# Kernel optimization log

Hardware: AMD Instinct MI355X
Metric: run time of the kernel (lower is better)

Reference implementation:

```python
import math
import jax, jax.numpy as jnp
from jax import lax
import numpy as np


D_MODEL = 1024
BATCH = 2
SEQ = 8192
DEPTH = 4

GRID_W = 64
CTX_LEN = 256
EPS = 1e-6

DN_H = 4
DN_DK = 128
DN_DV = 128
SHORT_CONV = 3
GLA_H = 4
GLA_DK = 64
GLA_DV = 128
GLA_RANK = 16
GLA_TAU = 16.0
CHUNK = 64
REC_SIZES = (DN_H * DN_DK, DN_H * DN_DK, DN_H * DN_DV, DN_H * DN_DV, 2 * DN_H, 2 * DN_H,
             GLA_H * GLA_DK, GLA_H * GLA_DK, GLA_H * GLA_DV, GLA_H * GLA_DV, 2 * GLA_RANK)
REC_IN = sum(REC_SIZES)
REC_MIX = DN_H * DN_DV + GLA_H * GLA_DV

ATT_H = 8
ATT_KVH = 2
ATT_G = ATT_H // ATT_KVH
ATT_HD = 128
ATT_QKV = (ATT_H + 2 * ATT_KVH) * ATT_HD
Q_BLOCK = 128
ROPE_THETA = 10000.0
ROPE_PAIRS = ATT_HD // 4

D_FF = 2816
FFN_CONV = 3


def _rms(x):
    xf = x.astype(jnp.float32)
    return (xf * lax.rsqrt(jnp.mean(xf * xf, axis=-1, keepdims=True) + EPS)).astype(x.dtype)


def _l2n(x):
    return x * lax.rsqrt(jnp.sum(x * x, axis=-1, keepdims=True) + EPS)


def _modulate(h, shift, scale):
    return h * (1.0 + scale) + shift


def _ada(cond, w, b):
    m = (jax.nn.silu(cond) @ w + b)[:, None, :]
    return jnp.split(m, 6, axis=-1)


def _dwconv(x, w):
    K = w.shape[0]
    p = K // 2
    T = x.shape[1]
    xp = jnp.pad(x, ((0, 0), (p, p), (0, 0)))
    out = xp[:, 0:T] * w[0]
    for i in range(1, K):
        out = out + xp[:, i:i + T] * w[i]
    return out


def _heads(a, n_heads):
    B, T, _ = a.shape
    return jnp.swapaxes(a.reshape(B, T, n_heads, -1), 1, 2)


def _tokens(a):
    B, H, T, hd = a.shape
    return jnp.swapaxes(a, 1, 2).reshape(B, T, H * hd)


def _identity(a):
    return a


def _reverse(a):
    return jnp.flip(a, axis=2)


def _delta_chunked(q, k, v, g, beta, s0):
    B, H, T, _ = q.shape
    dv = v.shape[-1]
    n = T // CHUNK
    q, k, v = (a.reshape(B, H, n, CHUNK, a.shape[-1]) for a in (q, k, v))
    g, beta = (a.reshape(B, H, n, CHUNK) for a in (g, beta))
    G = jnp.cumsum(g, axis=-1)
    incl = jnp.tril(jnp.ones((CHUNK, CHUNK), bool))
    decay = jnp.exp(jnp.where(incl, G[..., :, None] - G[..., None, :], -jnp.inf))
    kb = k * beta[..., None]
    A = jnp.tril(jnp.einsum('bhnid,bhnjd->bhnij', kb, k) * decay, -1)
    eye = jnp.eye(CHUNK, dtype=q.dtype)
    tinv = lax.linalg.triangular_solve(eye + A, jnp.broadcast_to(eye, A.shape),
                                       left_side=True, lower=True, unit_diagonal=True)
    u = tinv @ (v * beta[..., None])
    w = tinv @ (kb * jnp.exp(G)[..., None])
    intra = jnp.einsum('bhnid,bhnjd->bhnij', q, k) * decay
    q_dec = q * jnp.exp(G)[..., None]
    k_dec = k * jnp.exp(G[..., -1:] - G)[..., None]
    g_last = jnp.exp(G[..., -1])

    def step(S, xs):
        qd, kd, w_c, u_c, a_c, gl = xs
        v_new = u_c - w_c @ S
        o = qd @ S + a_c @ v_new
        return S * gl[..., None, None] + jnp.swapaxes(kd, -1, -2) @ v_new, o

    xs = tuple(jnp.moveaxis(a, 2, 0) for a in (q_dec, k_dec, w, u, intra, g_last))
    S, o = lax.scan(step, s0, xs)
    return jnp.moveaxis(o, 0, 2).reshape(B, H, T, dv), S


def _gla_chunked(q, k, v, log_a, s0):
    B, H, T, _ = q.shape
    dv = v.shape[-1]
    n = T // CHUNK
    q, k, v, log_a = (a.reshape(B, H, n, CHUNK, a.shape[-1]) for a in (q, k, v, log_a))
    b = jnp.cumsum(log_a, axis=3)
    b_mid = b[:, :, :, CHUNK // 2:CHUNK // 2 + 1]
    att = jnp.tril(jnp.einsum('bhnid,bhnjd->bhnij', q * jnp.exp(b - b_mid), k * jnp.exp(b_mid - b)))
    o_intra = att @ v
    q_inter = q * jnp.exp(b)
    k_state = k * jnp.exp(b[..., -1:, :] - b)
    a_last = jnp.exp(b[..., -1, :])

    def step(S, xs):
        qd, kd, vc, al = xs
        o = qd @ S
        return S * al[..., :, None] + jnp.swapaxes(kd, -1, -2) @ vc, o

    xs = tuple(jnp.moveaxis(a, 2, 0) for a in (q_inter, k_state, v, a_last))
    S, o_inter = lax.scan(step, s0, xs)
    o = o_intra + jnp.moveaxis(o_inter, 0, 2)
    return o.reshape(B, H, T, dv), S


def _bidir_scan(scan_fn, shared_c, dir_c, shared_l, dir_l, state_shape):
    out_c = 0.0
    out_l = 0.0
    for d in range(2):
        f = _identity if d == 0 else _reverse
        args_c = [f(a) for a in shared_c] + [f(a[d]) for a in dir_c]
        args_l = [f(a) for a in shared_l] + [f(a[d]) for a in dir_l]
        o_c, s_c = scan_fn(*args_c, jnp.zeros(state_shape, jnp.float32))
        o_l, _ = scan_fn(*args_l, s_c)
        out_c = out_c + f(o_c)
        out_l = out_l + f(o_l)
    return out_c, out_l


def _recurrent_mixer(h_c, h_l, w_in, conv_w, a_log, dt_bias, dn_norm, gla_w2, gla_b2, gla_norm, w_out):
    offs = np.cumsum(REC_SIZES)[:-1].tolist()
    f32 = jnp.float32

    def prep(h):
        B, T, _ = h.shape
        dq, dk, dv, dz, da, db, gq, gk, gv, gr, gg = jnp.split(h @ w_in, offs, axis=-1)
        qkv = jax.nn.silu(_dwconv(jnp.concatenate([dq, dk, dv], axis=-1), conv_w)).astype(f32)
        dq, dk, dv = jnp.split(qkv, [DN_H * DN_DK, 2 * DN_H * DN_DK], axis=-1)
        dq = _l2n(_heads(dq, DN_H)) * DN_DK ** -0.5
        dk = _l2n(_heads(dk, DN_H))
        dv = _heads(dv, DN_H)
        g = -jnp.exp(a_log) * jax.nn.softplus(da.astype(f32).reshape(B, T, 2, DN_H) + dt_bias)
        beta = jax.nn.sigmoid(db.astype(f32).reshape(B, T, 2, DN_H))
        g = jnp.transpose(g, (2, 0, 3, 1))
        beta = jnp.transpose(beta, (2, 0, 3, 1))
        gq = _heads(gq.astype(f32), GLA_H) * GLA_DK ** -0.5
        gk = _heads(gk.astype(f32), GLA_H)
        gv = _heads(gv.astype(f32), GLA_H)
        la = jnp.einsum('btdr,drk->dbtk', gg.astype(f32).reshape(B, T, 2, GLA_RANK), gla_w2) + gla_b2[:, None, None, :]
        la = jax.nn.log_sigmoid(la) / GLA_TAU
        la = jnp.transpose(la.reshape(2, B, T, GLA_H, GLA_DK), (0, 1, 3, 2, 4))
        return (dq, dk, dv), (g, beta), (gq, gk, gv), (la,), _heads(dz, DN_H), _heads(gr, GLA_H)

    dn_sc, dn_dc, gla_sc, gla_dc, z_c, r_c = prep(h_c)
    dn_sl, dn_dl, gla_sl, gla_dl, z_l, r_l = prep(h_l)
    B = h_l.shape[0]
    dn_c, dn_l = _bidir_scan(_delta_chunked, dn_sc, dn_dc, dn_sl, dn_dl, (B, DN_H, DN_DK, DN_DV))
    gla_c, gla_l = _bidir_scan(_gla_chunked, gla_sc, gla_dc, gla_sl, gla_dl, (B, GLA_H, GLA_DK, GLA_DV))

    def merge(dn, gla, z, r, dtype):
        dn = _rms(dn) * dn_norm * jax.nn.silu(z)
        gla = _rms(gla) * gla_norm * jax.nn.silu(r)
        return jnp.concatenate([_tokens(dn), _tokens(gla)], axis=-1).astype(dtype) @ w_out

    return merge(dn_c, gla_c, z_c, r_c, h_c.dtype), merge(dn_l, gla_l, z_l, r_l, h_l.dtype)


def _rope_half(x, ang):
    x1, x2 = jnp.split(x.astype(jnp.float32), 2, axis=-1)
    cos = jnp.cos(ang)[:, None, :]
    sin = jnp.sin(ang)[:, None, :]
    return jnp.concatenate([x1 * cos - x2 * sin, x1 * sin + x2 * cos], axis=-1)


def _rope2d(x, ang_row, ang_col):
    xr, xc = jnp.split(x, 2, axis=-1)
    return jnp.concatenate([_rope_half(xr, ang_row), _rope_half(xc, ang_col)], axis=-1).astype(x.dtype)


def _attend(q, k, v):
    s = jnp.einsum('bqkgd,bskd->bkgqs', q.astype(jnp.float32), k.astype(jnp.float32)) * ATT_HD ** -0.5
    p = jax.nn.softmax(s, axis=-1)
    return jnp.einsum('bkgqs,bskd->bqkgd', p.astype(v.dtype), v)


def _attention_mixer(h_c, h_l, w_qkv, q_norm, k_norm, w_out, ang_row, ang_col, need_ctx):
    def prep(h, rotary):
        B, T, _ = h.shape
        q, k, v = jnp.split(h @ w_qkv, [ATT_H * ATT_HD, (ATT_H + ATT_KVH) * ATT_HD], axis=-1)
        q = _rms(q.reshape(B, T, ATT_H, ATT_HD)) * q_norm
        k = _rms(k.reshape(B, T, ATT_KVH, ATT_HD)) * k_norm
        if rotary:
            q = _rope2d(q, ang_row, ang_col)
            k = _rope2d(k, ang_row, ang_col)
        return q.reshape(B, T, ATT_KVH, ATT_G, ATT_HD), k, v.reshape(B, T, ATT_KVH, ATT_HD)

    qc, kc, vc = prep(h_c, False)
    ql, kl, vl = prep(h_l, True)
    keys = jnp.concatenate([kc, kl], axis=1)
    vals = jnp.concatenate([vc, vl], axis=1)
    B, T, _ = h_l.shape
    nb = T // Q_BLOCK
    qb = jnp.moveaxis(ql.reshape(B, nb, Q_BLOCK, ATT_KVH, ATT_G, ATT_HD), 1, 0)
    ol = lax.map(lambda qblk: _attend(qblk, keys, vals), qb)
    ol = jnp.moveaxis(ol, 0, 1).reshape(B, T, ATT_H * ATT_HD) @ w_out
    if need_ctx:
        oc = _attend(qc, kc, vc).reshape(B, h_c.shape[1], ATT_H * ATT_HD) @ w_out
    else:
        oc = None
    return oc, ol


def _conv_ffn(h, w_up, conv_w, w_down):
    gate, val = jnp.split(h @ w_up, 2, axis=-1)
    gate = _dwconv(gate, conv_w)
    return (jax.nn.silu(gate) * val) @ w_down


def setup_inputs(seed: int = 0) -> dict:
    key = jax.random.key(seed)
    ks = iter(jax.random.split(key, 32))
    f32 = jnp.float32

    def nrm(shape, scale):
        return jax.random.normal(next(ks), shape, f32) * scale

    def gain(shape):
        return 1.0 + nrm(shape, 0.02)

    NE = (DEPTH + 1) // 2
    NO = DEPTH // 2
    dt = jnp.exp(jax.random.uniform(next(ks), (NE, 2, DN_H), f32, math.log(1e-3), math.log(1e-1)))
    return {
        'x': nrm((BATCH, SEQ, D_MODEL), 1.0),
        'c': nrm((BATCH, D_MODEL), 1.0),
        'ctx': nrm((BATCH, CTX_LEN, D_MODEL), 1.0),
        'c_ctx': nrm((D_MODEL,), 1.0),
        'mod_w': nrm((DEPTH, D_MODEL, 6 * D_MODEL), 0.5 * D_MODEL ** -0.5),
        'mod_b': nrm((DEPTH, 6 * D_MODEL), 0.02),
        'rec_w_in': nrm((NE, D_MODEL, REC_IN), D_MODEL ** -0.5),
        'rec_conv': nrm((NE, SHORT_CONV, 2 * DN_H * DN_DK + DN_H * DN_DV), 0.5),
        'dn_a_log': jnp.log(jax.random.uniform(next(ks), (NE, 2, DN_H), f32, 1.0, 16.0)),
        'dn_dt_bias': dt + jnp.log(-jnp.expm1(-dt)),
        'dn_norm': gain((NE, DN_DV)),
        'gla_w2': nrm((NE, 2, GLA_RANK, GLA_H * GLA_DK), GLA_RANK ** -0.5),
        'gla_b2': nrm((NE, 2, GLA_H * GLA_DK), 0.1),
        'gla_norm': gain((NE, GLA_DV)),
        'rec_w_out': nrm((NE, REC_MIX, D_MODEL), REC_MIX ** -0.5),
        'att_w_qkv': nrm((NO, D_MODEL, ATT_QKV), D_MODEL ** -0.5),
        'att_q_norm': gain((NO, ATT_HD)),
        'att_k_norm': gain((NO, ATT_HD)),
        'att_w_out': nrm((NO, ATT_H * ATT_HD, D_MODEL), (ATT_H * ATT_HD) ** -0.5),
        'ffn_w_up': nrm((DEPTH, D_MODEL, 2 * D_FF), D_MODEL ** -0.5),
        'ffn_conv': nrm((DEPTH, FFN_CONV, D_FF), 0.5),
        'ffn_w_down': nrm((DEPTH, D_FF, D_MODEL), D_FF ** -0.5),
        'final_norm': gain((D_MODEL,)),
    }


def reference(x, c, ctx, c_ctx, mod_w, mod_b, rec_w_in, rec_conv, dn_a_log, dn_dt_bias, dn_norm,
              gla_w2, gla_b2, gla_norm, rec_w_out, att_w_qkv, att_q_norm, att_k_norm, att_w_out,
              ffn_w_up, ffn_conv, ffn_w_down, final_norm):
# ... rest of the reference not shown
```

## Files before the change

kernel.hip:

```cpp
#include <hip/hip_runtime.h>
#include <hip/hip_cooperative_groups.h>
#include <cstdio>
#include <cstdint>
namespace cg = cooperative_groups;

#ifndef MK_COOP
#define MK_COOP 1
#endif

typedef unsigned short bf16_t;
typedef short bf16x8 __attribute__((ext_vector_type(8)));
typedef short s16x4 __attribute__((ext_vector_type(4)));
typedef float f32x16 __attribute__((ext_vector_type(16)));
typedef float f32x8 __attribute__((ext_vector_type(8)));
typedef float f32x4 __attribute__((ext_vector_type(4)));
typedef unsigned u32x4 __attribute__((ext_vector_type(4)));
#define DI __device__ __forceinline__
#define LBAR() do { asm volatile("s_waitcnt lgkmcnt(0)" ::: "memory"); __builtin_amdgcn_s_barrier(); asm volatile("" ::: "memory"); } while (0)
#define MFMA32(a, b, c) __builtin_amdgcn_mfma_f32_32x32x16_bf16((a), (b), (c), 0, 0, 0)

constexpr int DM = 1024, TB = 8448, CTXL = 256, LAT = 8192, MROWS = 2 * TB;
constexpr int NCH = 132;
constexpr int DFF = 2816;
constexpr int NREC = 3840;
// ... 87 lines not shown
    const unsigned G = gridDim.x * gridDim.y * gridDim.z;
    unsigned sum, cnt, mine, sp = 0u;
    for (;;) {
        sum = 0u; cnt = 0u; mine = 0u;
#pragma unroll
        for (unsigned j = 0; j < 16; ++j) { const unsigned c = xb_ld(&bar[XB_XCNT(j)]); sum += c; cnt += (c > 0u) ? 1u : 0u; mine = (j == x) ? c : mine; }
        if (sum == G) break;
        __builtin_amdgcn_s_sleep(1);
        if ((++sp & 255u) == 0u) { if (xb_ld(&bar[XB_TMO])) break; if (sp > XB_SPIN_CAP) { atomicAdd(&bar[XB_TMO], 1u); break; } }
    }
    nloc = mine > 0u ? mine : 1u; nx = cnt > 0u ? cnt : 1u;
}
DI void xcd_barrier(const XcdBarrier& b) {
    asm volatile("s_waitcnt vmcnt(0)" ::: "memory");
    __syncthreads();
    if (threadIdx.x == 0) {
        unsigned* bar = b.bar;
        __builtin_amdgcn_s_waitcnt(0);
        unsigned nloc = b.st[0], nx = b.st[1];
        if (nloc == 0u) { xcd_barrier_complete(bar, b.x, nloc, nx); b.st[0] = nloc; b.st[1] = nx; }
        const unsigned old = xb_add(&bar[XB_XSUB(b.x)], 1u);
        const unsigned gen = old / nloc;
        if (old + 1u == (gen + 1u) * nloc) {
            __builtin_amdgcn_fence(__ATOMIC_RELEASE, "agent");
            asm volatile("s_waitcnt vmcnt(0)" ::: "memory");
            const unsigned og = xb_add(&bar[XB_TOP], 1u);
            const unsigned tg = og / nx;
            if (og + 1u == (tg + 1u) * nx) xb_add(&bar[XB_TOPGEN], 1u);
            else XB_SPIN(xb_ld(&bar[XB_TOPGEN]) == tg, bar);
            __builtin_amdgcn_fence(__ATOMIC_ACQUIRE, "agent");
            xb_add(&bar[XB_XGEN(b.x)], 1u);
            asm volatile("s_waitcnt vmcnt(0)" ::: "memory");
        } else {
            XB_SPIN(xb_ld(&bar[XB_XGEN(b.x)]) == gen, bar);
            __builtin_amdgcn_fence(__ATOMIC_ACQUIRE, "agent");
            asm volatile("s_waitcnt vmcnt(0)" ::: "memory");
        }
    }
    __syncthreads();
}

__device__ __forceinline__ void ph_init(const P& p, char* lds) {
  const int tid = TIDX();
  float* sc = (float*)lds;
  float* red = sc + 3072;
  for (int i = tid; i < 3072; i += 512) { const int r = i >> 10, k = i & 1023; const float v = r < 2 ? p.c[r * 1024 + k] : p.c_ctx[k]; sc[i] = siluf(v); }
  __syncthreads();
  float* mods = (float*)(p.ws + OFF_MODS);
  for (int job = BIDX(); job < 192; job += GDIM()) {
    const int col = job * 128 + (tid & 127), kq = tid >> 7;
    const int L = col / 6144, cl = col - L * 6144;
    const float* w = p.mod_w + ((size_t)L * 1024 + kq * 256) * 6144 + cl;
    float a0 = 0.f, a1 = 0.f, a2 = 0.f;
#pragma unroll 8
    for (int k = 0; k < 256; ++k) { const float wv = w[(size_t)k * 6144]; const int kk = kq * 256 + k; a0 += sc[kk] * wv; a1 += sc[1024 + kk] * wv; a2 += sc[2048 + kk] * wv; }
    red[(kq * 3 + 0) * 128 + (tid & 127)] = a0; red[(kq * 3 + 1) * 128 + (tid & 127)] = a1; red[(kq * 3 + 2) * 128 + (tid & 127)] = a2;
    __syncthreads();
    if (tid < 384) { const int r = tid >> 7, cc = tid & 127; const int c2 = job * 128 + cc; const int L2 = c2 / 6144, cl2 = c2 - L2 * 6144;
      const float s = red[(0 * 3 + r) * 128 + cc] + red[(1 * 3 + r) * 128 + cc] + red[(2 * 3 + r) * 128 + cc] + red[(3 * 3 + r) * 128 + cc] + p.mod_b[L2 * 6144 + cl2];
      mods[((size_t)L2 * 3 + r) * 6144 + cl2] = s; }
    __syncthreads();
  }
  f32x4* xr = (f32x4*)(p.ws + OFF_XRES);
  for (size_t i = (size_t)BIDX() * 512 + tid; i < (size_t)MROWS * 256; i += (size_t)GDIM() * 512) {
    const int R = (int)(i >> 8), c4 = (int)(i & 255); const int b = R >= TB ? 1 : 0, pp = R - b * TB;
    const float* src = pp < CTXL ? p.ctx + ((size_t)b * CTXL + pp) * 1024 : p.x + ((size_t)b * LAT + (pp - CTXL)) * 1024;
    xr[i] = *(const f32x4*)(src + c4 * 4);
  }
}

DI int rec_src_col(int n) { if (n < 2048) return n; if (n < 3584) return n + 16; if (n < 3600) return 2048 + (n - 3584); if (n < 3632) return n; return -1; }
__device__ __forceinline__ void cvt_weight(const float* __restrict__ W, bf16_t* __restrict__ Wt, int K, int Nsrc, int Npad, bool perm, int skipb) {
  const size_t items = (size_t)Npad * (K >> 3);
  const int bid = BIDX() - skipb, nb = GDIM() - skipb;
  if (bid < 0) return;
  for (size_t it = (size_t)bid * 512 + TIDX(); it < items; it += (size_t)nb * 512) {
    const int n = (int)(it % Npad), kb = (int)(it / Npad);
    const int s = perm ? rec_src_col(n) : n;
    float v[8];
#pragma unroll
    for (int j = 0; j < 8; ++j) v[j] = s >= 0 ? W[(size_t)(kb * 8 + j) * Nsrc + s] : 0.f;
    u32x4 w = {cvtpk(v[0], v[1]), cvtpk(v[2], v[3]), cvtpk(v[4], v[5]), cvtpk(v[6], v[7])};
    *(u32x4*)(Wt + (size_t)n * K + kb * 8) = w;
  }
}

__device__ __forceinline__ void ph_norm(const P& p, int L, int which, int mode, int skipb) {
  const int tid = TIDX(), wid = tid >> 6, lane = tid & 63, l16 = lane & 15, sub = lane >> 4;
  const float* xr = (const float*)(p.ws + OFF_XRES);
  bf16_t* hb = (bf16_t*)(p.ws + OFF_HBF);
  const float* mods = (const float*)(p.ws + OFF_MODS) + (size_t)L * 3 * 6144;
  const int bid = BIDX() - skipb, nb = GDIM() - skipb;
  if (bid < 0) return;
  const int nquads = mode == 0 ? MROWS / 4 : (mode == 1 ? 2 * LAT / 4 : 2 * CTXL / 4);
  for (int q = bid * 8 + wid; q < nquads; q += nb * 8) {
    int R4;
    if (mode == 0) R4 = q * 4; else if (mode == 1) R4 = q < LAT / 4 ? CTXL + q * 4 : TB + CTXL + (q - LAT / 4) * 4; else R4 = q < CTXL / 4 ? q * 4 : TB + (q - CTXL / 4) * 4;
    const int R = R4 + sub;
    const float* row = xr + (size_t)R * 1024 + l16 * 4;
    f32x4 v[16]; float ss = 0.f;
#pragma unroll
    for (int i = 0; i < 16; ++i) v[i] = *(const f32x4*)(row + i * 64);
#pragma unroll
    for (int i = 0; i < 16; ++i) ss += v[i][0] * v[i][0] + v[i][1] * v[i][1] + v[i][2] * v[i][2] + v[i][3] * v[i][3];
    ss += __shfl_xor(ss, 1); ss += __shfl_xor(ss, 2); ss += __shfl_xor(ss, 4); ss += __shfl_xor(ss, 8);
    const float rs = rsqrtf(ss * (1.f / 1024.f) + EPSF);
    const float* mr = mods + (size_t)modrow_of(R) * 6144 + which * 3072 + l16 * 4;
    bf16_t* dst = hb + (size_t)R * 1024 + l16 * 4;
#pragma unroll
    for (int i = 0; i < 16; ++i) { const f32x4 sh = *(const f32x4*)(mr + i * 64), scl = *(const f32x4*)(mr + 1024 + i * 64);
      float o[4];
#pragma unroll
      for (int j = 0; j < 4; ++j) o[j] = v[i][j] * rs * (1.f + scl[j]) + sh[j];
      uint2 w; w.x = cvtpk(o[0], o[1]); w.y = cvtpk(o[2], o[3]);
      *(uint2*)(dst + i * 64) = w; }
  }
}

struct EpiRec { bf16_t* P1; bf16_t* P2; float* SM;
  DI void operator()(int row, int col, float v) const {
    if (col < 1536) P1[(size_t)row * 1536 + col] = f2bf(v);
    else if (col < 3584) P2[(size_t)row * 2048 + (col - 1536)] = f2bf(v);
    else { const int lc = col - 3584; if (lc < 48) SM[(size_t)row * 64 + lc] = v; } } };
struct EpiBf { bf16_t* O; int ldc;
  DI void operator()(int row, int col, float v) const { O[(size_t)row * ldc + col] = f2bf(v); } };
struct EpiRes { float* X; const float* gate;
  DI void operator()(int row, int col, float v) const { float* q = X + (size_t)row * 1024 + col; *q = *q + gate[(size_t)modrow_of(row) * 6144 + col] * v; } };

template <class Epi>
__device__ __forceinline__ void gemm_phase(char* lds, const bf16_t* __restrict__ A, int lda, const bf16_t* __restrict__ Bt, int K, int nN, const Epi epi, bool skipctx = false) {
  const int tid = TIDX(), wid = tid >> 6, lane = tid & 63, r32 = lane & 31, hi = lane >> 5;
  const int wm = wid >> 1, wn = wid & 1;
  const int nk = K >> 6;
  constexpr int RS = 144, ASZ = 256 * RS, BSZ = 128 * RS, STG = ASZ + BSZ;
  const int ntiles = (skipctx ? 64 : MROWS / 256) * nN;
  const int srow = tid >> 3, spc = tid & 7;
  for (int t = BIDX(); t < ntiles; t += GDIM()) {
    int pm = t / nN; const int pn = t - pm * nN; if (skipctx) pm = pm + 1 + (pm >= 32 ? 1 : 0);
    const bf16_t* Ab = A + (size_t)(pm * 256 + srow) * lda + spc * 8;
    const bf16_t* Bb = Bt + (size_t)(pn * 128 + srow) * K + spc * 8;
    f32x16 acc00 = {}, acc01 = {}, acc10 = {}, acc11 = {};
    bf16x8 ra0, ra1, ra2, ra3, rb0, rb1;
#define GLOAD(kt) do { const int ko = (kt) * 64; ra0 = *(const bf16x8*)(Ab + ko); ra1 = *(const bf16x8*)(Ab + (size_t)64 * lda + ko); ra2 = *(const bf16x8*)(Ab + (size_t)128 * lda + ko); \
    ra3 = *(const bf16x8*)(Ab + (size_t)192 * lda + ko); rb0 = *(const bf16x8*)(Bb + ko); rb1 = *(const bf16x8*)(Bb + (size_t)64 * K + ko); } while (0)
#define SWRITE(buf) do { char* sb = lds + (buf) * STG + srow * RS + spc * 16; *(bf16x8*)(sb) = ra0; *(bf16x8*)(sb + 64 * RS) = ra1; *(bf16x8*)(sb + 128 * RS) = ra2; *(bf16x8*)(sb + 192 * RS) = ra3; \
    *(bf16x8*)(sb + ASZ) = rb0; *(bf16x8*)(sb + ASZ + 64 * RS) = rb1; } while (0)
    GLOAD(0); SWRITE(0); __syncthreads();
    for (int kt = 0; kt < nk; ++kt) {
      const int cur = kt & 1;
      if (kt + 1 < nk) GLOAD(kt + 1);
      const char* ab = lds + cur * STG + (64 * wm + r32) * RS + hi * 16;
      const char* bb = lds + cur * STG + ASZ + (64 * wn + r32) * RS + hi * 16;
#pragma unroll
      for (int ks = 0; ks < 4; ++ks) {
        const bf16x8 a0 = *(const bf16x8*)(ab + ks * 32), a1 = *(const bf16x8*)(ab + 32 * RS + ks * 32);
        const bf16x8 b0 = *(const bf16x8*)(bb + ks * 32), b1 = *(const bf16x8*)(bb + 32 * RS + ks * 32);
        acc00 = MFMA32(a0, b0, acc00); acc01 = MFMA32(a0, b1, acc01); acc10 = MFMA32(a1, b0, acc10); acc11 = MFMA32(a1, b1, acc11);
      }
      if (kt + 1 < nk) SWRITE(cur ^ 1);
      __syncthreads();
    }
#undef GLOAD
#undef SWRITE
    const int row0 = pm * 256 + 64 * wm, col0 = pn * 128 + 64 * wn + r32;
#pragma unroll
    for (int r = 0; r < 16; ++r) { const int rr = row0 + crow(r, hi);
// ... 718 lines not shown
    __syncthreads(); SWAIT(); SWRITE(1, SO);
    RESC(alA); __syncthreads();
  }
  SBAR(); qkt(pB0, pB1, (bf16_t*)((char*)K_lds + SHM_K), qr, r32, hi);
  finishSM(pA0, pA1, alA, l_reg, pa0, pa1, pa2, pa3); SBAR();
  pv_d0(o, vb0, pa0, pa1, pa2, pa3); partialSM(pB0, pB1, m_reg, mnB, alB);
  __syncthreads(); RESC(alB);
  finishSM(pB0, pB1, alB, l_reg, pa0, pa1, pa2, pa3); SBAR();
  pv_d0(o, vb0 + (int)SHM_V, pa0, pa1, pa2, pa3);
  if (hi == 0) li_l[r32] = l_reg; asm volatile("s_waitcnt lgkmcnt(0)" ::: "memory");
  float rli[16];
#pragma unroll
  for (int r = 0; r < 16; ++r) rli[r] = __builtin_amdgcn_rcpf(li_l[crow(r, hi)]);
  bf16_t* Ow = Ob + (long)(wid * QBLK) * LDO;
#pragma unroll
  for (int r = 0; r < 16; ++r) { int orow = crow(r, hi);
    for (int d0 = 0; d0 < 4; ++d0) Ow[(long)orow * LDO + d0 * 32 + r32] = f2bf(o[d0][r] * rli[r]); }
#undef SLOAD
#undef SWRITE
#undef SWAIT
#undef RESC
}
}

__device__ __forceinline__ void ph_attn(const P& p, char* lds, bool need_ctx) {
  const bf16_t* QKV = (const bf16_t*)(p.ws + OFF_D); bf16_t* hb = (bf16_t*)(p.ws + OFF_HBF);
  const int nunits = need_ctx ? 528 : 512;
  for (int u = BIDX(); u < nunits; u += GDIM()) {
    int b, h, seq; size_t qrow;
    if (u < 512) { b = u >> 8; const int rem = u & 255; h = rem >> 5; qrow = (size_t)b * TB + CTXL + (size_t)(rem & 31) * 256; seq = TB; }
    else { const int uu = u - 512; b = uu >> 3; h = uu & 7; qrow = (size_t)b * TB; seq = CTXL; }
    const int kvh = h >> 2;
    const bf16_t* Kh = QKV + (size_t)b * TB * 1536 + 1024 + kvh * 128;
    const bf16_t* Vh = QKV + (size_t)b * TB * 1536 + 1280 + kvh * 128;
    at::attn_dense_body(QKV + qrow * 1536 + h * 128, Kh, Vh, hb + qrow * 1024 + h * 128, seq, lds);
    __syncthreads();
  }
}

__device__ __forceinline__ void ph_final(const P& p) {
  const int tid = TIDX(), wid = tid >> 6, lane = tid & 63;
  const float* xr = (const float*)(p.ws + OFF_XRES);
  for (int q = BIDX() * 8 + wid; q < 2 * LAT; q += GDIM() * 8) {
    const int b = q >> 13, t = q & (LAT - 1); const float* row = xr + ((size_t)b * TB + CTXL + t) * 1024;
    f32x4 v[4]; float ss = 0.f;
#pragma unroll
    for (int i = 0; i < 4; ++i) { v[i] = *(const f32x4*)(row + i * 256 + lane * 4); ss += v[i][0] * v[i][0] + v[i][1] * v[i][1] + v[i][2] * v[i][2] + v[i][3] * v[i][3]; }
    ss = wave_sum(ss); const float rs = rsqrtf(ss * (1.f / 1024.f) + EPSF);
#pragma unroll
    for (int i = 0; i < 4; ++i) { const int c0 = i * 256 + lane * 4; const f32x4 g = *(const f32x4*)(p.final_norm + c0); f32x4 o = v[i] * rs * g; *(f32x4*)(p.out + (size_t)q * 1024 + c0) = o; }
  }
}

#ifndef ONLY_PH
#define ONLY_PH -1
#endif
#define EN(x) (ONLY_PH < 0 || ONLY_PH == (x))
#ifndef PROBE_REP
#define PROBE_REP -1
#endif
#define RUN(cls, ...) do { if (EN(cls)) { for (int rep_ = 0; rep_ < ((PROBE_REP == (cls)) ? 2 : 1); ++rep_) { if (rep_) xcd_barrier(*xbp); __VA_ARGS__; } } } while (0)
enum { OP_INIT, OP_N1FULL, OP_IN, OP_PREP, OP_D1, OP_SCAN, OP_MERGE, OP_OUTLAT, OP_OUTCTX_N2LAT, OP_N2CTX, OP_UP, OP_ACT, OP_DOWNLAT, OP_DOWNCTX_N1LAT, OP_N1CTX,
       OP_QKV, OP_QKNORM, OP_ATTN, OP_N2FULL, OP_FINAL };
constexpr int NPHASES = 48;
__device__ __forceinline__ void decode_phase(int ph, int& op, int& L) {
  if (ph == 0) { op = OP_INIT; L = 0; return; }
  if (ph == NPHASES - 1) { op = OP_FINAL; L = 3; return; }
  int q = ph - 1;
  if (q < 14) { L = 0; if (q == 0) { op = OP_N1FULL; return; } q -= 1; }
  else if (q < 25) { L = 1; q -= 14; }
  else if (q < 38) { L = 2; q -= 25; }
  else { L = 3; q -= 38; }
  if ((L & 1) == 0) {
    if (q < 5) { op = OP_IN + q; return; }
    q -= 5;
  } else {
    if (q < 3) { op = OP_QKV + q; return; }
    q -= 3;
  }
  if (L < 3) { const int t[8] = {OP_OUTLAT, OP_OUTCTX_N2LAT, OP_N2CTX, OP_UP, OP_ACT, OP_DOWNLAT, OP_DOWNCTX_N1LAT, OP_N1CTX}; op = t[q]; }
  else { const int t[5] = {OP_OUTLAT, OP_N2FULL, OP_UP, OP_ACT, OP_DOWNLAT}; op = t[q]; }
}
__device__ __forceinline__ void run_phase(const P& p0, int ph, char* lds, const XcdBarrier* xbp) {
  P p = p0; { size_t zoff = 0; asm volatile("" : "+s"(zoff)); p.ws = p0.ws + zoff; }
  int op, L; decode_phase(ph, op, L);
  const int e = L >> 1, o = L >> 1;
  bf16_t* W1 = (bf16_t*)(p.ws + OFF_WC); bf16_t* W2 = (bf16_t*)(p.ws + OFF_WC + WC_W2); bf16_t* W3 = (bf16_t*)(p.ws + OFF_W3);
  bf16_t* hb = (bf16_t*)(p.ws + OFF_HBF); float* xr = (float*)(p.ws + OFF_XRES);
  const float* mods = (const float*)(p.ws + OFF_MODS) + (size_t)L * 3 * 6144;
#define CVT_MIX(LL, skipb) do { const int L_ = (LL); if ((L_ & 1) == 0) { cvt_weight(p.rec_w_in + (size_t)(L_ >> 1) * 1024 * 3632, W1, 1024, 3632, NREC, true, skipb); cvt_weight(p.rec_w_out + (size_t)(L_ >> 1) * 1024 * 1024, W3, 1024, 1024, 1024, false, skipb); } \
    else { cvt_weight(p.att_w_qkv + (size_t)(L_ >> 1) * 1024 * 1536, W1, 1024, 1536, 1536, false, skipb); cvt_weight(p.att_w_out + (size_t)(L_ >> 1) * 1024 * 1024, W3, 1024, 1024, 1024, false, skipb); } } while (0)
#define CVT_FFN(LL, skipb) do { const int L_ = (LL); cvt_weight(p.ffn_w_up + (size_t)L_ * 1024 * 5632, W1, 1024, 5632, 5632, false, skipb); cvt_weight(p.ffn_w_down + (size_t)L_ * DFF * 1024, W2, DFF, 1024, 1024, false, skipb); } while (0)
  switch (op) {
    case OP_INIT: RUN(0, ph_init(p, lds); CVT_MIX(0, 0)); break;
    case OP_N1FULL: RUN(1, ph_norm(p, L, 0, 0, 0)); break;
    case OP_IN: RUN(2, gemm8(lds, hb, 1024, W1, 1024, NREC, 0, EpiRec8{(bf16_t*)(p.ws + OFF_D + D_P1), (bf16_t*)(p.ws + OFF_D + D_P2), (float*)(p.ws + OFF_SM)})); break;
    case OP_PREP: RUN(3, ph_dnprep(p, lds, e)); break;
    case OP_D1: RUN(4, ph_dn_d1(p, lds); ph_gla_b(p, lds, e)); break;
    case OP_SCAN: RUN(5, if (BIDX() < 64) { dn_scan(p, lds, BIDX()); } else if (BIDX() < 128) { gla_scan(p, lds, BIDX() - 64, e); });
        if (PROBE_REP == 55) { xcd_barrier(*xbp); if (BIDX() < 64) { dn_scan(p, lds, BIDX()); } }
        if (PROBE_REP == 56) { xcd_barrier(*xbp); if (BIDX() >= 64 && BIDX() < 128) { gla_scan(p, lds, BIDX() - 64, e); } }
        break;
    case OP_MERGE: RUN(7, ph_merge(p, e)); break;
    case OP_QKV: RUN(2, gemm8(lds, hb, 1024, W1, 1024, 1536, 0, EpiBf8{(bf16_t*)(p.ws + OFF_D), 1536})); break;
    case OP_QKNORM: if (EN(9)) ph_qknorm(p, lds, o); break;
    case OP_ATTN: RUN(10, ph_attn(p, lds, L != 3)); break;
    case OP_OUTLAT: if (EN(2)) { gemm8(lds, hb, 1024, W3, 1024, 1024, 1, EpiRes8{xr, mods + 2 * 1024}); if (L == 3) CVT_FFN(L, 0); } break;
    case OP_OUTCTX_N2LAT: if (EN(2)) { if (BIDX() < 8) gemm8(lds, hb, 1024, W3, 1024, 1024, 2, EpiRes8{xr, mods + 2 * 1024}); else ph_norm(p, L, 1, 1, 8); CVT_FFN(L, 8); } break;
    case OP_N2CTX: if (EN(1)) ph_norm(p, L, 1, 2, 0); break;
    case OP_N2FULL: if (EN(1)) ph_norm(p, L, 1, 0, 0); break;
    case OP_UP: RUN(2, gemm8(lds, hb, 1024, W1, 1024, 5632, L == 3 ? 1 : 0, EpiBf8{(bf16_t*)(p.ws + OFF_D), 5632})); break;
    case OP_ACT: if (EN(8)) ph_ffnact(p, L); break;
    case OP_DOWNLAT: if (EN(2)) gemm8(lds, (const bf16_t*)(p.ws + OFF_D) + DFF, 5632, W2, DFF, 1024, 1, EpiRes8{xr, mods + 5 * 1024}); break;
    case OP_DOWNCTX_N1LAT: if (EN(2)) { if (BIDX() < 8) gemm8(lds, (const bf16_t*)(p.ws + OFF_D) + DFF, 5632, W2, DFF, 1024, 2, EpiRes8{xr, mods + 5 * 1024}); else ph_norm(p, L + 1, 0, 1, 8); CVT_MIX(L + 1, 8); } break;
    case OP_N1CTX: if (EN(1)) ph_norm(p, L + 1, 0, 2, 0); break;
    case OP_FINAL: if (EN(11)) ph_final(p); break;
  }
#undef CVT_MIX
#undef CVT_FFN
}

template <bool COOP>
__global__ void __launch_bounds__(512, 1) mk_kernel(P p, int ph0, int ph1) {
  extern __shared__ __attribute__((aligned(16))) char smem[];
  if constexpr (COOP) {
    if (ph0 < 0) cg::this_grid().sync();
    volatile LAS unsigned* st = (volatile LAS unsigned*)(smem + LDS_BYTES);
    if (threadIdx.x < 4) st[threadIdx.x] = 0u;
    __syncthreads();
    XcdBarrier xb = xcd_barrier_post((unsigned*)(p.ws + OFF_BAR), st);
    for (int ph = ph0; ph < ph1; ++ph) {
      run_phase(p, ph, smem, &xb);
      if (ph + 1 < ph1) xcd_barrier(xb);
      if (PROBE_REP == 99 && ph == 0) { for (int q = 0; q < 20; ++q) xcd_barrier(xb); }
    }
  } else {
    for (int ph = ph0; ph < ph1; ++ph) run_phase(p, ph, smem, nullptr);
  }
}

extern "C" void kernel_launch(void* const* d_in, const int* in_sizes, int n_in, void* d_out, int out_size, void* d_ws, size_t ws_size, hipStream_t stream) {
  if (n_in != 23 || ws_size < WS_NEED) { fprintf(stderr, "kernel_launch: bad n_in %d or ws %zu < %zu\n", n_in, ws_size, (size_t)WS_NEED); return; }
  P p{};
  const float** f = (const float**)&p;
  for (int i = 0; i < 23; ++i) f[i] = (const float*)d_in[i];
  p.out = (float*)d_out; p.ws = (char*)d_ws;
  static int inited = 0, grid_blocks = 0;
  if (!inited) {
    hipFuncSetAttribute((const void*)mk_kernel<true>, hipFuncAttributeMaxDynamicSharedMemorySize, LDS_BYTES + 16);
    hipFuncSetAttribute((const void*)mk_kernel<false>, hipFuncAttributeMaxDynamicSharedMemorySize, LDS_BYTES);
    int dev = 0, cus = 0, per_cu = 0;
    hipGetDevice(&dev); hipDeviceGetAttribute(&cus, hipDeviceAttributeMultiprocessorCount, dev);
    hipOccupancyMaxActiveBlocksPerMultiprocessor(&per_cu, mk_kernel<true>, 512, LDS_BYTES + 16);
    if (per_cu > 1) per_cu = 1;
    grid_blocks = cus * per_cu; if (grid_blocks > 256) grid_blocks = 256; if (grid_blocks < 128) grid_blocks = 128;
    inited = 1;
  }
#if MK_COOP
  int ph0 = 0, ph1 = NPHASES;
  void* args[] = {&p, &ph0, &ph1};
  hipMemsetAsync((char*)d_ws + OFF_BAR, 0, 3456 * 4, stream);
  hipError_t er = hipLaunchCooperativeKernel((const void*)mk_kernel<true>, dim3(grid_blocks), dim3(512), args, LDS_BYTES + 16, stream);
  if (er != hipSuccess) fprintf(stderr, "cooperative launch failed: %s (grid %d)\n", hipGetErrorString(er), grid_blocks);
#else
  for (int ph = 0; ph < NPHASES; ++ph) hipLaunchKernelGGL(mk_kernel<false>, dim3(256), dim3(512), LDS_BYTES, stream, p, ph, ph + 1);
#endif
}
```

Baseline: 5.564 ms.

## Split-K context GEMMs across all blocks and fold partials into norm phase

The context-stream out-projection and FFN-down GEMMs previously ran on only 8 blocks while the other blocks did the latent norm. They now run as split-K GEMMs over 128 or 176 blocks, each writing fp32 partials to workspace. The following ctx norm phase sums the partials, applies the gated residual and RMS-norm modulation in one pass. This spreads a long serial tail across the grid, at the cost of extra fp32 partial traffic and the latent norm and weight conversion now running on every block after the GEMM. The workspace pointer is also cast to the global address space.

```diff
diff --git a/kernel.hip b/kernel.hip
--- a/kernel.hip
+++ b/kernel.hip
@@ -193,6 +193,76 @@
     for (int j = 0; j < 8; ++j) v[j] = s >= 0 ? W[(size_t)(kb * 8 + j) * Nsrc + s] : 0.f;
     u32x4 w = {cvtpk(v[0], v[1]), cvtpk(v[2], v[3]), cvtpk(v[4], v[5]), cvtpk(v[6], v[7])};
     *(u32x4*)(Wt + (size_t)n * K + kb * 8) = w;
+  }
+}
+
+__device__ __forceinline__ void gemm_ctx_split(char* lds, const bf16_t* __restrict__ A, int lda, const bf16_t* __restrict__ Bt, int ldb, int Ks, float* __restrict__ PART) {
+  const int tid = TIDX(), wid = tid >> 6, lane = tid & 63, r32 = lane & 31, hi = lane >> 5;
+  const int wm = wid >> 1, wn = wid & 1;
+  const int nk = Ks >> 6;
+  constexpr int RS = 144, ASZ = 256 * RS, BSZ = 128 * RS, STG = ASZ + BSZ;
+  const int srow = tid >> 3, spc = tid & 7;
+  const int w = BIDX(); const int ks = w >> 4, j = w & 15; const int pm = (j >> 3) ? 33 : 0, pn = j & 7;
+  const bf16_t* Ab = A + (size_t)(pm * 256 + srow) * lda + (size_t)ks * Ks + spc * 8;
+  const bf16_t* Bb = Bt + (size_t)(pn * 128 + srow) * ldb + (size_t)ks * Ks + spc * 8;
+  f32x16 acc00 = {}, acc01 = {}, acc10 = {}, acc11 = {};
+  bf16x8 ra0, ra1, ra2, ra3, rb0, rb1;
+#define GLOAD(kt) do { const int ko = (kt) * 64; ra0 = *(const bf16x8*)(Ab + ko); ra1 = *(const bf16x8*)(Ab + (size_t)64 * lda + ko); ra2 = *(const bf16x8*)(Ab + (size_t)128 * lda + ko); \
+    ra3 = *(const bf16x8*)(Ab + (size_t)192 * lda + ko); rb0 = *(const bf16x8*)(Bb + ko); rb1 = *(const bf16x8*)(Bb + (size_t)64 * ldb + ko); } while (0)
+#define SWRITE(buf) do { char* sb = lds + (buf) * STG + srow * RS + spc * 16; *(bf16x8*)(sb) = ra0; *(bf16x8*)(sb + 64 * RS) = ra1; *(bf16x8*)(sb + 128 * RS) = ra2; *(bf16x8*)(sb + 192 * RS) = ra3; \
+    *(bf16x8*)(sb + ASZ) = rb0; *(bf16x8*)(sb + ASZ + 64 * RS) = rb1; } while (0)
+  GLOAD(0); SWRITE(0); __syncthreads();
+  for (int kt = 0; kt < nk; ++kt) {
+    const int cur = kt & 1;
+    if (kt + 1 < nk) GLOAD(kt + 1);
+    const char* ab = lds + cur * STG + (64 * wm + r32) * RS + hi * 16;
+    const char* bb = lds + cur * STG + ASZ + (64 * wn + r32) * RS + hi * 16;
+#pragma unroll
+    for (int k4 = 0; k4 < 4; ++k4) {
+      const bf16x8 a0 = *(const bf16x8*)(ab + k4 * 32), a1 = *(const bf16x8*)(ab + 32 * RS + k4 * 32);
+      const bf16x8 b0 = *(const bf16x8*)(bb + k4 * 32), b1 = *(const bf16x8*)(bb + 32 * RS + k4 * 32);
+      acc00 = MFMA32(a0, b0, acc00); acc01 = MFMA32(a0, b1, acc01); acc10 = MFMA32(a1, b0, acc10); acc11 = MFMA32(a1, b1, acc11);
+    }
+    if (kt + 1 < nk) SWRITE(cur ^ 1);
+    __syncthreads();
+  }
+#undef GLOAD
+#undef SWRITE
+  float* pb = PART + ((size_t)ks * 512 + (pm ? 256 : 0) + 64 * wm) * 1024 + pn * 128 + 64 * wn + r32;
+#pragma unroll
+  for (int r = 0; r < 16; ++r) { float* q = pb + (size_t)crow(r, hi) * 1024;
+    q[0] = acc00[r]; q[32] = acc01[r]; q[32 * 1024] = acc10[r]; q[32 * 1024 + 32] = acc11[r]; }
+}
+
+__device__ __forceinline__ void ph_ctx_fold_norm(const P& p, int L, int which, const float* __restrict__ part, int nsplit, const float* __restrict__ gate) {
+  const int tid = TIDX(), wid = tid >> 6, lane = tid & 63;
+  float* xr = (float*)(p.ws + OFF_XRES); bf16_t* hb = (bf16_t*)(p.ws + OFF_HBF);
+  const float* mods = (const float*)(p.ws + OFF_MODS) + (size_t)L * 3 * 6144;
+  for (int cr = BIDX() * 8 + wid; cr < 2 * CTXL; cr += GDIM() * 8) {
+    const int R = cr < CTXL ? cr : TB + (cr - CTXL);
+    float* row = xr + (size_t)R * 1024 + lane * 4;
+    const float* pr = part + (size_t)cr * 1024 + lane * 4;
+    f32x4 v[4], a[4];
+#pragma unroll
+    for (int i = 0; i < 4; ++i) { v[i] = *(const f32x4*)(row + i * 256); a[i] = *(const f32x4*)(pr + i * 256); }
+    for (int sp = 1; sp < nsplit; ++sp) {
+#pragma unroll
+      for (int i = 0; i < 4; ++i) a[i] += *(const f32x4*)(pr + (size_t)sp * 512 * 1024 + i * 256);
+    }
+    float ss = 0.f;
+#pragma unroll
+    for (int i = 0; i < 4; ++i) { v[i] += *(const f32x4*)(gate + 2 * 6144 + i * 256 + lane * 4) * a[i]; *(f32x4*)(row + i * 256) = v[i];
+      ss += v[i][0] * v[i][0] + v[i][1] * v[i][1] + v[i][2] * v[i][2] + v[i][3] * v[i][3]; }
+    ss = wave_sum(ss);
+    const float rs = rsqrtf(ss * (1.f / 1024.f) + EPSF);
+    const float* mr = mods + (size_t)2 * 6144 + which * 3072 + lane * 4;
+#pragma unroll
+    for (int i = 0; i < 4; ++i) { const f32x4 sh = *(const f32x4*)(mr + i * 256), scl = *(const f32x4*)(mr + 1024 + i * 256);
+      float o[4];
+#pragma unroll
+      for (int j = 0; j < 4; ++j) o[j] = v[i][j] * rs * (1.f + scl[j]) + sh[j];
+      uint2 w; w.x = cvtpk(o[0], o[1]); w.y = cvtpk(o[2], o[3]);
+      *(uint2*)(hb + (size_t)R * 1024 + i * 256 + lane * 4) = w; }
   }
 }
 
@@ -1077,12 +1147,13 @@
   else { const int t[5] = {OP_OUTLAT, OP_N2FULL, OP_UP, OP_ACT, OP_DOWNLAT}; op = t[q]; }
 }
 __device__ __forceinline__ void run_phase(const P& p0, int ph, char* lds, const XcdBarrier* xbp) {
-  P p = p0; { size_t zoff = 0; asm volatile("" : "+s"(zoff)); p.ws = p0.ws + zoff; }
+  P p = p0; { typedef __attribute__((address_space(1))) char gchar_t; size_t wi = (size_t)p0.ws; asm volatile("" : "+s"(wi)); p.ws = (char*)(gchar_t*)wi; }
   int op, L; decode_phase(ph, op, L);
   const int e = L >> 1, o = L >> 1;
   bf16_t* W1 = (bf16_t*)(p.ws + OFF_WC); bf16_t* W2 = (bf16_t*)(p.ws + OFF_WC + WC_W2); bf16_t* W3 = (bf16_t*)(p.ws + OFF_W3);
   bf16_t* hb = (bf16_t*)(p.ws + OFF_HBF); float* xr = (float*)(p.ws + OFF_XRES);
   const float* mods = (const float*)(p.ws + OFF_MODS) + (size_t)L * 3 * 6144;
+  float* PART = (float*)(p.ws + OFF_D + D_END_F);
 #define CVT_MIX(LL, skipb) do { const int L_ = (LL); if ((L_ & 1) == 0) { cvt_weight(p.rec_w_in + (size_t)(L_ >> 1) * 1024 * 3632, W1, 1024, 3632, NREC, true, skipb); cvt_weight(p.rec_w_out + (size_t)(L_ >> 1) * 1024 * 1024, W3, 1024, 1024, 1024, false, skipb); } \
     else { cvt_weight(p.att_w_qkv + (size_t)(L_ >> 1) * 1024 * 1536, W1, 1024, 1536, 1536, false, skipb); cvt_weight(p.att_w_out + (size_t)(L_ >> 1) * 1024 * 1024, W3, 1024, 1024, 1024, false, skipb); } } while (0)
 #define CVT_FFN(LL, skipb) do { const int L_ = (LL); cvt_weight(p.ffn_w_up + (size_t)L_ * 1024 * 5632, W1, 1024, 5632, 5632, false, skipb); cvt_weight(p.ffn_w_down + (size_t)L_ * DFF * 1024, W2, DFF, 1024, 1024, false, skipb); } while (0)
@@ -1101,14 +1172,14 @@
     case OP_QKNORM: if (EN(9)) ph_qknorm(p, lds, o); break;
     case OP_ATTN: RUN(10, ph_attn(p, lds, L != 3)); break;
     case OP_OUTLAT: if (EN(2)) { gemm8(lds, hb, 1024, W3, 1024, 1024, 1, EpiRes8{xr, mods + 2 * 1024}); if (L == 3) CVT_FFN(L, 0); } break;
-    case OP_OUTCTX_N2LAT: if (EN(2)) { if (BIDX() < 8) gemm8(lds, hb, 1024, W3, 1024, 1024, 2, EpiRes8{xr, mods + 2 * 1024}); else ph_norm(p, L, 1, 1, 8); CVT_FFN(L, 8); } break;
-    case OP_N2CTX: if (EN(1)) ph_norm(p, L, 1, 2, 0); break;
+    case OP_OUTCTX_N2LAT: if (EN(2)) { if (BIDX() < 128) gemm_ctx_split(lds, hb, 1024, W3, 1024, 128, PART); ph_norm(p, L, 1, 1, 0); CVT_FFN(L, 0); } break;
+    case OP_N2CTX: if (EN(1)) ph_ctx_fold_norm(p, L, 1, PART, 8, mods + 2 * 1024); break;
     case OP_N2FULL: if (EN(1)) ph_norm(p, L, 1, 0, 0); break;
     case OP_UP: RUN(2, gemm8(lds, hb, 1024, W1, 1024, 5632, L == 3 ? 1 : 0, EpiBf8{(bf16_t*)(p.ws + OFF_D), 5632})); break;
     case OP_ACT: if (EN(8)) ph_ffnact(p, L); break;
     case OP_DOWNLAT: if (EN(2)) gemm8(lds, (const bf16_t*)(p.ws + OFF_D) + DFF, 5632, W2, DFF, 1024, 1, EpiRes8{xr, mods + 5 * 1024}); break;
-    case OP_DOWNCTX_N1LAT: if (EN(2)) { if (BIDX() < 8) gemm8(lds, (const bf16_t*)(p.ws + OFF_D) + DFF, 5632, W2, DFF, 1024, 2, EpiRes8{xr, mods + 5 * 1024}); else ph_norm(p, L + 1, 0, 1, 8); CVT_MIX(L + 1, 8); } break;
-    case OP_N1CTX: if (EN(1)) ph_norm(p, L + 1, 0, 2, 0); break;
+    case OP_DOWNCTX_N1LAT: if (EN(2)) { if (BIDX() < 176) gemm_ctx_split(lds, (const bf16_t*)(p.ws + OFF_D) + DFF, 5632, W2, DFF, 256, PART); ph_norm(p, L + 1, 0, 1, 0); CVT_MIX(L + 1, 0); } break;
+    case OP_N1CTX: if (EN(1)) ph_ctx_fold_norm(p, L + 1, 0, PART, 11, mods + 5 * 1024); break;
     case OP_FINAL: if (EN(11)) ph_final(p); break;
   }
 #undef CVT_MIX
@@ -1143,7 +1214,9 @@
   static int inited = 0, grid_blocks = 0;
   if (!inited) {
     hipFuncSetAttribute((const void*)mk_kernel<true>, hipFuncAttributeMaxDynamicSharedMemorySize, LDS_BYTES + 16);
+#if !MK_COOP
     hipFuncSetAttribute((const void*)mk_kernel<false>, hipFuncAttributeMaxDynamicSharedMemorySize, LDS_BYTES);
+#endif
     int dev = 0, cus = 0, per_cu = 0;
     hipGetDevice(&dev); hipDeviceGetAttribute(&cus, hipDeviceAttributeMultiprocessorCount, dev);
     hipOccupancyMaxActiveBlocksPerMultiprocessor(&per_cu, mk_kernel<true>, 512, LDS_BYTES + 16);
```

New measurement: 5.476 ms. Within noise of the previous version (-1.6%).
